# Performance work log

Measured on AMD Instinct MI355X. Metric: run time of the kernel, lower is better.

Reference implementation:

```python
"""Hybrid decoder trunk: interleaved RetNet retention / Griffin RG-LRU token mixers,
each followed by a dense SwiGLU FFN, with Gemma-2 style sandwich RMSNorm.

Layer i uses mixer (i mod 2): even layers = multi-scale retention (chunkwise
recurrent form), odd layers = RG-LRU recurrent block (conv4 + real-gated LRU).

Inputs:
  x            (BATCH, SEQ, D_MODEL) float32 residual stream
  ret_*        retention params stacked over the N_RET retention layers
  lru_*        RG-LRU params stacked over the N_LRU recurrent layers
  norm_g       (DEPTH, 4, D_MODEL) gains: pre-mix, post-mix, pre-ffn, post-ffn
  ffn_w_in     (DEPTH, D_MODEL, 2*D_FF), ffn_w_out (DEPTH, D_FF, D_MODEL)
Output:
  (BATCH, SEQ, D_MODEL)
"""
import jax, jax.numpy as jnp
from jax import lax

D_MODEL = 1024
BATCH = 4
SEQ = 8192
DEPTH = 2

N_MIXERS = 2
N_RET = (DEPTH + 1) // 2
N_LRU = DEPTH // 2

RET_HEADS = D_MODEL // 256
RET_DK = 256
RET_DV = 2 * RET_DK
RET_QK_W = RET_HEADS * RET_DK
RET_V_W = RET_HEADS * RET_DV
RET_CHUNK = 128
ROPE_BASE = 10000.0

LRU_WIDTH = 1536
LRU_BLOCK = 256
LRU_BLOCKS = LRU_WIDTH // LRU_BLOCK
LRU_CONV = 4
LRU_C = 8.0

D_FF = ((8 * D_MODEL // 3 + 255) // 256) * 256

NORM_EPS = 1e-6


def rms_norm(x, g):
    xf = x.astype(jnp.float32)
    y = xf * lax.rsqrt(jnp.mean(xf * xf, axis=-1, keepdims=True) + NORM_EPS)
    return (y * g.astype(jnp.float32)).astype(x.dtype)


def rope(x, pos):
    half = x.shape[-1] // 2
    inv = 1.0 / (ROPE_BASE ** (jnp.arange(half, dtype=jnp.float32) / half))
    ang = pos.astype(jnp.float32)[:, None] * inv[None, :]
    cos = jnp.cos(ang)[None, :, None, :]
    sin = jnp.sin(ang)[None, :, None, :]
    x1, x2 = x[..., :half], x[..., half:]
    return jnp.concatenate([x1 * cos - x2 * sin, x1 * sin + x2 * cos], axis=-1)


def retention_mixer(x, w_in, w_out):
    """Multi-scale retention, chunkwise recurrent form. x: (B, S, D)."""
    B, S, _ = x.shape
    H, DK, DV, C = RET_HEADS, RET_DK, RET_DV, RET_CHUNK
    N = S // C
    proj = x @ w_in
    q, k, v, g = jnp.split(proj, [RET_QK_W, 2 * RET_QK_W, 2 * RET_QK_W + RET_V_W], axis=-1)
    pos = jnp.arange(S)
    q = rope(q.reshape(B, S, H, DK).astype(jnp.float32), pos)
    k = rope(k.reshape(B, S, H, DK).astype(jnp.float32), pos) * (DK ** -0.5)
    v = v.reshape(B, S, H, DV).astype(jnp.float32)

    log_gamma = jnp.log1p(-jnp.exp2(-5.0 - jnp.arange(H, dtype=jnp.float32)))
    idx = jnp.arange(C, dtype=jnp.float32)
    rel = idx[:, None] - idx[None, :]
    causal = rel >= 0
    decay = jnp.where(causal[None],
                      jnp.exp(jnp.where(causal, rel, 0.0)[None] * log_gamma[:, None, None]),
                      0.0)
    q_decay = jnp.exp((idx[:, None] + 1.0) * log_gamma[None, :])
    k_decay = jnp.exp((C - 1.0 - idx[:, None]) * log_gamma[None, :])
    chunk_decay = jnp.exp(C * log_gamma)

    qc = q.reshape(B, N, C, H, DK)
    kc = k.reshape(B, N, C, H, DK)
    vc = v.reshape(B, N, C, H, DV)

    scores = jnp.einsum('bnqhd,bnkhd->bnhqk', qc, kc) * decay[None, None]
    intra = jnp.einsum('bnhqk,bnkhe->bnqhe', scores, vc)

    def step(state, inp):
        qi, ki, vi = inp
        out = jnp.einsum('bchd,bhde->bche', qi, state) * q_decay[None, :, :, None]
        state = state * chunk_decay[None, :, None, None] + jnp.einsum(
            'bchd,bche->bhde', ki * k_decay[None, :, :, None], vi)
        return state, out

    state0 = jnp.zeros((B, H, DK, DV), jnp.float32)
    _, inter = lax.scan(step, state0, (qc.transpose(1, 0, 2, 3, 4),
                                       kc.transpose(1, 0, 2, 3, 4),
                                       vc.transpose(1, 0, 2, 3, 4)))
    o = (intra + inter.transpose(1, 0, 2, 3, 4)).reshape(B, S, H, DV)

    mu = jnp.mean(o, axis=-1, keepdims=True)
    oc = o - mu
    o = oc * lax.rsqrt(jnp.mean(oc * oc, axis=-1, keepdims=True) + NORM_EPS)
    o = o.reshape(B, S, RET_V_W).astype(x.dtype) * jax.nn.silu(g)
    return o @ w_out


def rglru_mixer(x, w_in, conv_w, conv_b, gate_w, gate_b, a_param, w_out):
    """Griffin recurrent block: gelu branch * RG-LRU(conv4(x)). x: (B, S, D)."""
    B, S, _ = x.shape
    proj = x @ w_in
    y_branch, u = jnp.split(proj, 2, axis=-1)
    y_branch = jax.nn.gelu(y_branch, approximate=True)

    u = lax.conv_general_dilated(
        u, conv_w[:, None, :], window_strides=(1,), padding=[(LRU_CONV - 1, 0)],
        dimension_numbers=('NWC', 'WIO', 'NWC'), feature_group_count=LRU_WIDTH) + conv_b

    ub = u.reshape(B, S, LRU_BLOCKS, LRU_BLOCK)
    gates = jnp.einsum('bsnk,gnkj->gbsnj', ub, gate_w) + gate_b[:, None, None]
    gates = jax.nn.sigmoid(gates.astype(jnp.float32)).reshape(2, B, S, LRU_WIDTH)
    r, i = gates[0], gates[1]

    log_a = -LRU_C * r * jax.nn.softplus(-a_param.astype(jnp.float32))
    a = jnp.exp(log_a)
    mult = jnp.sqrt(-jnp.expm1(2.0 * log_a))
    b = mult * (i * u.astype(jnp.float32))

    def combine(lhs, rhs):
        a1, b1 = lhs
        a2, b2 = rhs
        return a1 * a2, a2 * b1 + b2

    _, h = lax.associative_scan(combine, (a, b), axis=1)
    return (h.astype(x.dtype) * y_branch) @ w_out


def swiglu_ffn(x, w_in, w_out):
    gate, up = jnp.split(x @ w_in, 2, axis=-1)
    return (jax.nn.silu(gate) * up) @ w_out


def setup_inputs(seed: int = 0) -> dict:
    key = jax.random.key(seed)
    ks = jax.random.split(key, 16)
    f32 = jnp.float32

    def normal(k, shape, fan_in):
        return jax.random.normal(k, shape, f32) * (fan_in ** -0.5)

    x = jax.random.normal(ks[0], (BATCH, SEQ, D_MODEL), f32)
    ret_w_in = normal(ks[1], (N_RET, D_MODEL, 2 * RET_QK_W + 2 * RET_V_W), D_MODEL)
    ret_w_out = normal(ks[2], (N_RET, RET_V_W, D_MODEL), RET_V_W)
    lru_w_in = normal(ks[3], (N_LRU, D_MODEL, 2 * LRU_WIDTH), D_MODEL)
    lru_conv_w = normal(ks[4], (N_LRU, LRU_CONV, LRU_WIDTH), LRU_CONV)
    lru_conv_b = 0.01 * jax.random.normal(ks[5], (N_LRU, LRU_WIDTH), f32)
    lru_gate_w = normal(ks[6], (N_LRU, 2, LRU_BLOCKS, LRU_BLOCK, LRU_BLOCK), LRU_BLOCK)
    lru_gate_b = 0.01 * jax.random.normal(ks[7], (N_LRU, 2, LRU_BLOCKS, LRU_BLOCK), f32)
    a0 = jax.random.uniform(ks[8], (N_LRU, LRU_WIDTH), f32, minval=0.9, maxval=0.999)
    lru_a_param = jnp.log(a0) - jnp.log1p(-a0)
    lru_w_out = normal(ks[9], (N_LRU, LRU_WIDTH, D_MODEL), LRU_WIDTH)
    norm_g = 1.0 + 0.02 * jax.random.normal(ks[10], (DEPTH, 4, D_MODEL), f32)
    ffn_w_in = normal(ks[11], (DEPTH, D_MODEL, 2 * D_FF), D_MODEL)
    ffn_w_out = normal(ks[12], (DEPTH, D_FF, D_MODEL), D_FF)
    return {"x": x, "ret_w_in": ret_w_in, "ret_w_out": ret_w_out,
            "lru_w_in": lru_w_in, "lru_conv_w": lru_conv_w, "lru_conv_b": lru_conv_b,
            "lru_gate_w": lru_gate_w, "lru_gate_b": lru_gate_b, "lru_a_param": lru_a_param,
            "lru_w_out": lru_w_out, "norm_g": norm_g,
            "ffn_w_in": ffn_w_in, "ffn_w_out": ffn_w_out}


def reference(x, ret_w_in, ret_w_out, lru_w_in, lru_conv_w, lru_conv_b, lru_gate_w,
              lru_gate_b, lru_a_param, lru_w_out, norm_g, ffn_w_in, ffn_w_out):
    for layer in range(DEPTH):
        j = layer // N_MIXERS
        h = rms_norm(x, norm_g[layer, 0])
        if layer % N_MIXERS == 0:
            m = retention_mixer(h, ret_w_in[j], ret_w_out[j])
        else:
            m = rglru_mixer(h, lru_w_in[j], lru_conv_w[j], lru_conv_b[j], lru_gate_w[j],
                            lru_gate_b[j], lru_a_param[j], lru_w_out[j])
        x = x + rms_norm(m, norm_g[layer, 1])
        f = swiglu_ffn(rms_norm(x, norm_g[layer, 2]), ffn_w_in[layer], ffn_w_out[layer])
        x = x + rms_norm(f, norm_g[layer, 3])
    return x
```

## Files before the change

kernel.hip:

```cpp
#include <hip/hip_runtime.h>
#include <hip/hip_cooperative_groups.h>
#include <cstdio>
#include <cstdint>
namespace cg = cooperative_groups;

#ifndef MK_MULTI
#define MK_MULTI 0
#endif

#define LAS __attribute__((address_space(3)))
typedef unsigned short bf16_t;
typedef short bf16x8 __attribute__((ext_vector_type(8)));
typedef short s16x4 __attribute__((ext_vector_type(4)));
typedef float f32x4 __attribute__((ext_vector_type(4)));
typedef float f32x2 __attribute__((ext_vector_type(2)));
typedef unsigned u32x4 __attribute__((ext_vector_type(4)));
typedef unsigned u32x2 __attribute__((ext_vector_type(2)));

constexpr int MTOK = 32768, SEQ = 8192, DM = 1024;
constexpr int DFF = 2816, LW = 1536;
constexpr float EPS = 1e-6f;
constexpr size_t MiB = 1u << 20;
constexpr size_t WS_WRIN = 0, WS_WROUT = 12 * MiB, WS_WLIN = 16 * MiB, WS_WG = 22 * MiB, WS_WLOUT = 23 * MiB + MiB / 2,
                 WS_WFIN = 26 * MiB + MiB / 2, WS_WFOUT = 48 * MiB + MiB / 2;
// ... 7 lines not shown
constexpr int LDS_BYTES = 147456;
constexpr int NPHASE = 19;

__device__ __forceinline__ unsigned cvt_pk_bf16(float lo, float hi) { unsigned r; asm volatile("v_cvt_pk_bf16_f32 %0, %1, %2" : "=v"(r) : "v"(lo), "v"(hi)); return r; }
__device__ __forceinline__ float bf_lo(unsigned w) { return __uint_as_float(w << 16); }
__device__ __forceinline__ float bf_hi(unsigned w) { return __uint_as_float(w & 0xffff0000u); }
__device__ __forceinline__ void store8(bf16_t* p, f32x4 v0, f32x4 v1) {
    u32x4 w; w.x = cvt_pk_bf16(v0[0], v0[1]); w.y = cvt_pk_bf16(v0[2], v0[3]); w.z = cvt_pk_bf16(v1[0], v1[1]); w.w = cvt_pk_bf16(v1[2], v1[3]);
    *(u32x4*)p = w;
}
__device__ __forceinline__ float wave_sum(float v) {
#pragma unroll
    for (int o = 1; o < 64; o <<= 1) v += __shfl_xor(v, o);
    return v;
}
__device__ __forceinline__ float sigmoidf_(float x) { return 1.0f / (1.0f + __expf(-x)); }

namespace pg8 {
constexpr int BM = 256, BK = 64, HALF = 128, HTB = HALF * BK * 2, STAGE_BYTES = 8 * HTB, NXCD = 8, WGM = 8;
__host__ __device__ __forceinline__ int lds_byte(int r, int c) { const int st = (r >> 4) * 2 + (c >> 5), rr = r & 15, cc = c & 31, ob = rr * 64 + cc * 2; return st * 1024 + (ob ^ (((ob >> 9) & 1) << 5)); }
__host__ __device__ __forceinline__ void stage_rc(int b, int& R, int& C) { const int st = b / 1024, sb = b % 1024, swz = sb ^ (((sb >> 9) & 1) << 5); R = (st >> 1) * 16 + swz / 64; C = (st & 1) * 32 + (swz % 64) / 2; }
__host__ __device__ __forceinline__ int perm32(int rho) { const int n = rho >> 4, i = rho & 15; return 8 * (i >> 2) + 4 * n + (i & 3); }

struct Unit { int pm, pn; };
struct Gemm { const bf16_t* A; const bf16_t* Bt; int M, N, K, lda, ldb, npg; size_t goffA; };

struct StaticOrder {
    int nM, nN, nwg, G, c;
    __host__ __device__ void init(int M, int N, int G_, int c_) { nM = M / BM; nN = N / BM; nwg = nM * nN; G = G_; c = c_; }
    __host__ __device__ bool next(int i, Unit& u) const {
        const long L = (long)i * G + c; if (L >= nwg) return false;
        int wgid = (int)L; { const int q = nwg / NXCD, r = nwg % NXCD, xcd = wgid % NXCD, off = wgid / NXCD; wgid = (xcd < r ? xcd * (q + 1) : r * (q + 1) + (xcd - r) * q) + off; }
        const int nig = WGM * nN, gid = wgid / nig, fm = gid * WGM, gsz = (nM - fm) < WGM ? (nM - fm) : WGM;
        u.pm = fm + ((wgid % nig) % gsz); u.pn = (wgid % nig) / gsz; return true;
    }
};

template <class Epi>
__device__ __forceinline__ void gemm_phase(LAS unsigned char* lds, const Gemm g, const StaticOrder& S, const Epi& E) {
    const int tid = threadIdx.x, wid = __builtin_amdgcn_readfirstlane(tid >> 6), lane = tid & 63, wr = wid >> 2, wc = wid & 3, fr = lane & 15, fq = lane >> 4;
    const int K = g.K, nt = K / BK;
    unsigned voffA[2], voffB[2];
#pragma unroll
    for (int i = 0; i < 2; ++i) { int R, C; stage_rc(tid * 16 + i * 8192, R, C); const int Rb = (R & ~31) + perm32(R & 31);
        voffA[i] = (unsigned)(R * g.lda + C) * 2u; voffB[i] = (unsigned)(Rb * g.ldb + C) * 2u; }
    const size_t kstep = (size_t)(BK * 2);
    const size_t hstepA = (size_t)HALF * g.lda * 2, hstepB = (size_t)HALF * g.ldb * 2;
    const size_t tstepA = 2 * hstepA, tstepB = 2 * hstepB;
    const unsigned ldsw = (unsigned)wid * 1024u;
    const int aoff = lds_byte(wr * 64 + fr, fq * 8), boff = lds_byte(wc * 32 + fr, fq * 8);
#define PG8_SA(b, h) (((b) * 2 + (h)) * HTB)
#define PG8_SB(b, h) ((4 + (b) * 2 + (h)) * HTB)
#define PG8_STAGE(bufoff, gbase, voff) do { _Pragma("unroll") for (int _i = 0; _i < 2; ++_i) \
// ... 9 lines not shown
#define PG8_APTR(u) ((const char*)g.A + (size_t)(u).pm * tstepA + (size_t)((u).pn / g.npg) * g.goffA)
#define PG8_BPTR(u) ((const char*)g.Bt + (size_t)(u).pn * tstepB)
    Unit cur, nxt; int ui = 0;
    if (!S.next(0, cur)) return;
    f32x4 acc[2][2][4][2];
#pragma unroll
    for (int a = 0; a < 2; ++a)
#pragma unroll
        for (int b = 0; b < 2; ++b)
#pragma unroll
            for (int m = 0; m < 4; ++m)
#pragma unroll
                for (int n = 0; n < 2; ++n) acc[a][b][m][n] = (f32x4){0.f, 0.f, 0.f, 0.f};
    bf16x8 At[4][2], B0[2][2], B1[2][2];
    const char* cA = PG8_APTR(cur); const char* cB = PG8_BPTR(cur);
    PG8_STAGE(PG8_SB(0, 0), cB, voffB); PG8_STAGE(PG8_SA(0, 0), cA, voffA); PG8_STAGE(PG8_SB(0, 1), cB + hstepB, voffB); PG8_STAGE(PG8_SA(0, 1), cA + hstepA, voffA);
    if (wr == 1) PG8_BAR;
    PG8_WAIT_V(4); PG8_BAR;
    PG8_STAGE(PG8_SB(1, 0), cB + kstep, voffB); PG8_STAGE(PG8_SA(1, 0), cA + kstep, voffA); PG8_STAGE(PG8_SB(1, 1), cB + hstepB + kstep, voffB);
    PG8_WAIT_V(6); PG8_BAR;
    for (;;) {
        const bool has_next = S.next(ui + 1, nxt);
        const char* nA = has_next ? PG8_APTR(nxt) : cA; const char* nB = has_next ? PG8_BPTR(nxt) : cB;
        for (int t = 0; t < nt; t += 2) {
            const bool last = (t == nt - 2);
            const char* a1 = cA + (size_t)(t + 1) * kstep;
            const char* a2 = last ? nA : cA + (size_t)(t + 2) * kstep; const char* b2 = last ? nB : cB + (size_t)(t + 2) * kstep;
            const char* a3 = a2 + kstep; const char* b3 = b2 + kstep;
            PG8_LDB(B0, 0, 0); PG8_SCHED; PG8_LDA(At, 0, 0); PG8_STAGE(PG8_SA(1, 1), a1 + hstepA, voffA);
            PG8_WAIT_L(8); PG8_BAR; PG8_WAIT_L(0); PG8_MMA(0, 0, At, B0); PG8_BAR; PG8_SCHED;
            PG8_LDB(B1, 0, 1); PG8_STAGE(PG8_SB(0, 0), b2, voffB);
            PG8_BAR; PG8_WAIT_L(0); PG8_MMA(0, 1, At, B1); PG8_BAR;
            PG8_LDA(At, 0, 1); PG8_STAGE(PG8_SA(0, 0), a2, voffA);
            PG8_BAR; PG8_WAIT_L(0); PG8_MMA(1, 0, At, B0); PG8_BAR; PG8_SCHED;
            PG8_STAGE(PG8_SB(0, 1), b2 + hstepB, voffB);
            PG8_WAIT_V(6); PG8_BAR; PG8_MMA(1, 1, At, B1); PG8_BAR;
            PG8_LDB(B0, 1, 0); PG8_SCHED; PG8_LDA(At, 1, 0); PG8_STAGE(PG8_SA(0, 1), a2 + hstepA, voffA);
            PG8_WAIT_L(8); PG8_BAR; PG8_WAIT_L(0); PG8_MMA(0, 0, At, B0); PG8_BAR; PG8_SCHED;
            PG8_LDB(B1, 1, 1); PG8_STAGE(PG8_SB(1, 0), b3, voffB);
            PG8_BAR; PG8_WAIT_L(0); PG8_MMA(0, 1, At, B1); PG8_BAR;
            PG8_LDA(At, 1, 1); PG8_STAGE(PG8_SA(1, 0), a3, voffA);
            PG8_BAR; PG8_WAIT_L(0); PG8_MMA(1, 0, At, B0); PG8_BAR; PG8_SCHED;
            PG8_STAGE(PG8_SB(1, 1), b3 + hstepB, voffB);
            PG8_WAIT_V(6); PG8_BAR; PG8_MMA(1, 1, At, B1); PG8_BAR;
        }
        E(acc, cur, wr, wc, fr, fq);
        if (!has_next) break;
#pragma unroll
        for (int a = 0; a < 2; ++a)
#pragma unroll
            for (int b = 0; b < 2; ++b)
#pragma unroll
                for (int m = 0; m < 4; ++m)
#pragma unroll
                    for (int n = 0; n < 2; ++n) acc[a][b][m][n] = (f32x4){0.f, 0.f, 0.f, 0.f};
        cur = nxt; cA = nA; cB = nB; ++ui;
    }
    PG8_WAIT_V(0);
    if (wr == 0) PG8_BAR;
    PG8_BAR;
#undef PG8_SA
#undef PG8_SB
#undef PG8_STAGE
#undef PG8_LDA
#undef PG8_LDB
#undef PG8_MMA
#undef PG8_WAIT_V
#undef PG8_WAIT_L
#undef PG8_BAR
#undef PG8_SCHED
#undef PG8_APTR
#undef PG8_BPTR
}
}
// ... 9 lines not shown
            for (int m = 0; m < 4; ++m) { bf16_t* rowp = O + (size_t)(row0 + ai * 128 + m * 16) * ldc + col0;
#pragma unroll
                for (int bj = 0; bj < 2; ++bj) store8(rowp + bj * 128, acc[ai][bj][m][0], acc[ai][bj][m][1]); }
    }
};
struct EpiRetIn {
    bf16_t *Q, *K, *V, *G;
    __device__ __forceinline__ void operator()(const Acc& acc, const pg8::Unit& u, int wr, int wc, int fr, int fq) const {
        const int row0 = u.pm * 256 + wr * 64 + fr, cl = wc * 32 + 8 * fq;
        if (u.pn < 8) {
            const int head = u.pn & 3; bf16_t* dst = (u.pn < 4 ? Q : K) + head * 256 + cl; const float sc = u.pn < 4 ? 1.0f : 0.0625f;
            float inv[2][4];
#pragma unroll
            for (int n = 0; n < 2; ++n)
#pragma unroll
                for (int j = 0; j < 4; ++j) inv[n][j] = exp2f(-(float)(cl + 4 * n + j) * 0.10381025296523f);
#pragma unroll
            for (int ai = 0; ai < 2; ++ai)
#pragma unroll
                for (int m = 0; m < 4; ++m) { const int row = row0 + ai * 128 + m * 16; const float pos = (float)(row & (SEQ - 1));
                    f32x4 o1[2], o2[2];
#pragma unroll
                    for (int n = 0; n < 2; ++n)
#pragma unroll
                        for (int j = 0; j < 4; ++j) { float t = (pos * inv[n][j]) * 0.15915494309189535f; t = t - floorf(t);
                            const float s = __builtin_amdgcn_sinf(t), c = __builtin_amdgcn_cosf(t);
                            const float x1 = acc[ai][0][m][n][j], x2 = acc[ai][1][m][n][j];
                            o1[n][j] = (x1 * c - x2 * s) * sc; o2[n][j] = (x1 * s + x2 * c) * sc; }
                    bf16_t* rowp = dst + (size_t)row * 1024;
                    store8(rowp, o1[0], o1[1]); store8(rowp + 128, o2[0], o2[1]); }
        } else if (u.pn < 16) {
            bf16_t* dst = V + (u.pn - 8) * 256 + cl;
#pragma unroll
            for (int ai = 0; ai < 2; ++ai)
#pragma unroll
                for (int m = 0; m < 4; ++m) { bf16_t* rowp = dst + (size_t)(row0 + ai * 128 + m * 16) * 2048;
#pragma unroll
                    for (int bj = 0; bj < 2; ++bj) store8(rowp + bj * 128, acc[ai][bj][m][0], acc[ai][bj][m][1]); }
        } else {
            bf16_t* dst = G + (u.pn - 16) * 256 + cl;
#pragma unroll
            for (int ai = 0; ai < 2; ++ai)
#pragma unroll
                for (int m = 0; m < 4; ++m) { bf16_t* rowp = dst + (size_t)(row0 + ai * 128 + m * 16) * 2048;
#pragma unroll
                    for (int bj = 0; bj < 2; ++bj) { f32x4 v[2];
#pragma unroll
                        for (int n = 0; n < 2; ++n)
#pragma unroll
                            for (int j = 0; j < 4; ++j) { const float x = acc[ai][bj][m][n][j]; v[n][j] = x * sigmoidf_(x); }
                        store8(rowp + bj * 128, v[0], v[1]); } }
        }
    }
};
struct EpiSwiglu {
    bf16_t* Hd;
    __device__ __forceinline__ void operator()(const Acc& acc, const pg8::Unit& u, int wr, int wc, int fr, int fq) const {
        const int row0 = u.pm * 256 + wr * 64 + fr, col0 = u.pn * 128 + wc * 32 + 8 * fq;
#pragma unroll
        for (int ai = 0; ai < 2; ++ai)
#pragma unroll
            for (int m = 0; m < 4; ++m) { f32x4 v[2];
#pragma unroll
                for (int n = 0; n < 2; ++n)
#pragma unroll
                    for (int j = 0; j < 4; ++j) { const float gt = acc[ai][0][m][n][j]; v[n][j] = gt * sigmoidf_(gt) * acc[ai][1][m][n][j]; }
                store8(Hd + (size_t)(row0 + ai * 128 + m * 16) * DFF + col0, v[0], v[1]); }
    }
};
struct EpiLruIn {
    bf16_t *Y, *U;
    __device__ __forceinline__ void operator()(const Acc& acc, const pg8::Unit& u, int wr, int wc, int fr, int fq) const {
        const int row0 = u.pm * 256 + wr * 64 + fr; const bool isy = u.pn < 6;
        bf16_t* dst = (isy ? Y : U) + (isy ? u.pn : u.pn - 6) * 256 + wc * 32 + 8 * fq;
#pragma unroll
        for (int ai = 0; ai < 2; ++ai)
#pragma unroll
            for (int m = 0; m < 4; ++m) { bf16_t* rowp = dst + (size_t)(row0 + ai * 128 + m * 16) * LW;
#pragma unroll
                for (int bj = 0; bj < 2; ++bj) { f32x4 v[2];
#pragma unroll
                    for (int n = 0; n < 2; ++n)
#pragma unroll
                        for (int j = 0; j < 4; ++j) { const float x = acc[ai][bj][m][n][j];
                            const float z = 1.5957691216057308f * (x + 0.044715f * x * x * x);
                            v[n][j] = isy ? x * sigmoidf_(z) : x; }
                    store8(rowp + bj * 128, v[0], v[1]); } }
    }
};
struct EpiGates {
    const bf16_t* UC; const float* gate_b; const float* a_param; bf16_t* LA; bf16_t* Bo;
    __device__ __forceinline__ void operator()(const Acc& acc, const pg8::Unit& u, int wr, int wc, int fr, int fq) const {
        const int row0 = u.pm * 256 + wr * 64 + fr, blk = u.pn >> 1, t = u.pn & 1;
#pragma unroll
        for (int n = 0; n < 2; ++n) {
            const int cloc = 128 * t + wc * 32 + 8 * fq + 4 * n, ch0 = 256 * blk + cloc;
            const f32x4 br = *(const f32x4*)(gate_b + blk * 256 + cloc), bi = *(const f32x4*)(gate_b + (6 + blk) * 256 + cloc), ap = *(const f32x4*)(a_param + ch0);
            f32x4 sp;
#pragma unroll
            for (int j = 0; j < 4; ++j) sp[j] = -8.0f * log1pf(__expf(-ap[j]));
#pragma unroll
            for (int ai = 0; ai < 2; ++ai)
// ... 110 lines not shown
                    store8(hr + 512 * h + 8 * lane, v0, v1); } }
        }
    }
}

__device__ __forceinline__ bf16x8 tr_frag(const LAS unsigned char* p0, const LAS unsigned char* p1) {
    const s16x4 a = __builtin_amdgcn_ds_read_tr16_b64_v4i16((LAS s16x4*)p0);
    const s16x4 b = __builtin_amdgcn_ds_read_tr16_b64_v4i16((LAS s16x4*)p1);
    return __builtin_shufflevector(a, b, 0, 1, 2, 3, 4, 5, 6, 7);
}
__device__ __forceinline__ void phase_r1(LAS unsigned char* lds, const bf16_t* Kb, const bf16_t* Vb, bf16_t* ST, int G, int bid) {
    const int tid = threadIdx.x, w = __builtin_amdgcn_readfirstlane(tid >> 6), lane = tid & 63, li = lane & 15, g4 = lane >> 4, q4 = (lane & 15) >> 2, p4 = lane & 3;
    constexpr int KSTR = 544, VSTR = 96;
    LAS unsigned char* LK = lds; LAS unsigned char* LV = lds + 128 * KSTR;
    for (int unit = bid; unit < 256; unit += G) {
        const int b = unit >> 6, h = (unit >> 4) & 3, es = unit & 15, bh = unit >> 4;
        const float lg2 = log2f(1.0f - exp2f(-5.0f - (float)h));
        const float cd = exp2f(128.0f * lg2);
        const bf16_t* kbase = Kb + (size_t)(b * SEQ) * 1024 + h * 256;
        const bf16_t* vbase = Vb + (size_t)(b * SEQ) * 2048 + h * 512 + es * 32;
        const int vrow = tid >> 2, vc = tid & 3;
        const float kd = exp2f((float)(127 - vrow) * lg2);
        f32x4 S[2][2];
#pragma unroll
        for (int i = 0; i < 2; ++i)
#pragma unroll
            for (int j = 0; j < 2; ++j) S[i][j] = (f32x4){0.f, 0.f, 0.f, 0.f};
        u32x4 kr[2][8], vr[2];
#define R1_LOAD(buf, n_) do { const size_t ro_ = (size_t)(n_) * 128; \
        _Pragma("unroll") for (int i = 0; i < 8; ++i) { const int piece = tid + 512 * i; kr[buf][i] = *(const u32x4*)(kbase + (ro_ + (piece >> 5)) * 1024 + (piece & 31) * 8); } \
        vr[buf] = *(const u32x4*)(vbase + (ro_ + vrow) * 2048 + vc * 8); } while (0)
// ... 15 lines not shown
            _Pragma("unroll") for (int dt = 0; dt < 2; ++dt) _Pragma("unroll") for (int et = 0; et < 2; ++et) S[dt][et] = __builtin_amdgcn_mfma_f32_16x16x32_bf16(af[dt], bfr[et], S[dt][et], 0, 0, 0); } \
    } while (0)
        R1_LOAD(0, 0); R1_LOAD(1, 1);
        for (int n = 0; n < 62; n += 2) { R1_STEP(0, n); R1_STEP(1, n + 1); }
        R1_STORE(31);
        __syncthreads();
#undef R1_LOAD
#undef R1_STORE
#undef R1_STEP
    }
}

struct R2Unit { int r, bh, np, b, h, row0, nst; float lg2; };
__device__ __forceinline__ bool r2_decode(int i, int G, int bid, R2Unit& u) {
    const int unit = bid + G * i; if (unit >= 2048) return false;
    u.r = (unit >> 8) & 3; const int rest = (unit & 255) | ((unit >> 10) << 8); u.bh = rest >> 5; u.np = rest & 31; u.b = u.bh >> 2; u.h = u.bh & 3;
    u.row0 = u.b * SEQ + u.np * 256 + u.r * 64; u.nst = (u.np > 0 ? 4 : 0) + u.r + 1; u.lg2 = log2f(1.0f - exp2f(-5.0f - (float)u.h)); return true;
}
__device__ __forceinline__ void phase_r2(LAS unsigned char* lds, const bf16_t* Qb, const bf16_t* Kb, const bf16_t* Vb, bf16_t* Gb, const bf16_t* ST, int G, int bid, bf16_t* Gout, int rowmask) {
    const int tid = threadIdx.x, w = __builtin_amdgcn_readfirstlane(tid >> 6), lane = tid & 63, li = lane & 15, g4 = lane >> 4, q4 = (lane & 15) >> 2, p4 = lane & 3;
    constexpr int QSTR = 528, VSTR = 1056, PSTR = 144, SSTR = 144;
    LAS unsigned char* LQ = lds; LAS unsigned char* LK = lds + 33792; LAS unsigned char* LV = LK + 33792; LAS unsigned char* LP = LV + 67584; LAS unsigned char* LS = LK;
    R2Unit cu, nu; int ui = 0, cs = 0;
    if (!r2_decode(0, G, bid, cu)) return;
    u32x4 pf[12];
    f32x4 acc[4][4];
    const unsigned voV = (unsigned)((tid >> 6) * 4096 + (tid & 63) * 16), voK = (unsigned)((tid >> 5) * 2048 + (tid & 31) * 16), voS = (unsigned)((tid >> 3) * 512 + (tid & 7) * 16);
#define R2_PREFETCH(u_, s_) do { const int nstS_ = (u_).np > 0 ? 4 : 0; \
        if ((s_) < nstS_) { const char* stb = (const char*)(ST + ((size_t)((u_).bh * 32 + (u_).np) * 512) * 256 + (s_) * 64); \
            _Pragma("unroll") for (int i = 0; i < 8; ++i) pf[i] = *(const u32x4*)(stb + (size_t)i * 32768 + voS); } \
        else { const int key0 = (u_).b * SEQ + (u_).np * 256 + ((s_) - nstS_) * 64; \
// ... 97 lines not shown
            __syncthreads();
            LAS f32x2* red = (LAS f32x2*)LP;
            if (g4 == 0) {
#pragma unroll
                for (int it = 0; it < 4; ++it) red[(16 * it + li) * 8 + w] = (f32x2){s1[it], s2[it]};
            }
            __syncthreads();
#pragma unroll
            for (int it = 0; it < 4; ++it) { float a1 = 0.f, a2 = 0.f;
#pragma unroll
                for (int k = 0; k < 8; ++k) { const f32x2 t = red[(16 * it + li) * 8 + k]; a1 += t[0]; a2 += t[1]; }
                const float mu = a1 * (1.0f / 512.0f); const float var = fmaxf(a2 * (1.0f / 512.0f) - mu * mu, 0.0f); const float rstd = rsqrtf(var + EPS);
                bf16_t* grow = Gb + (size_t)(cu.row0 + 16 * it + li) * 2048 + cu.h * 512 + 64 * w + 4 * g4;
#pragma unroll
                for (int et = 0; et < 4; ++et) { const u32x2 gw2 = *(const u32x2*)(grow + 16 * et);
                    const float o0 = (acc[et][it][0] - mu) * rstd * bf_lo(gw2.x), o1 = (acc[et][it][1] - mu) * rstd * bf_hi(gw2.x);
                    const float o2 = (acc[et][it][2] - mu) * rstd * bf_lo(gw2.y), o3 = (acc[et][it][3] - mu) * rstd * bf_hi(gw2.y);
                    u32x2 o; o.x = cvt_pk_bf16(o0, o1); o.y = cvt_pk_bf16(o2, o3);
                    *(u32x2*)(Gout + (size_t)((cu.row0 + 16 * it + li) & rowmask) * 2048 + cu.h * 512 + 64 * w + 4 * g4 + 16 * et) = o; }
                asm volatile("" ::: "memory");
            }
            if (!have_next) break;
            ++ui;
        }
        cu = nu; cs = ns;
    }
#undef R2_PREFETCH
    __syncthreads();
}

__device__ __forceinline__ void unpack8(const u32x4 w, float* f) { f[0] = bf_lo(w.x); f[1] = bf_hi(w.x); f[2] = bf_lo(w.y); f[3] = bf_hi(w.y); f[4] = bf_lo(w.z); f[5] = bf_hi(w.z); f[6] = bf_lo(w.w); f[7] = bf_hi(w.w); }
__device__ __forceinline__ void phase_conv(const bf16_t* U, const float* cw, const float* cb, bf16_t* UC, int G, int bid) {
// ... 42 lines not shown
        float h0 = 0.f, h1 = 0.f;
        const f32x2* hp = Hc + (size_t)(b * 128) * 768 + cp; const f32x2* lp = Lc + (size_t)(b * 128) * 768 + cp;
        int cc = 0;
        for (; cc + 8 <= c; cc += 8) { f32x2 hh[8], ll[8];
#pragma unroll
            for (int k = 0; k < 8; ++k) { hh[k] = hp[(size_t)(cc + k) * 768]; ll[k] = lp[(size_t)(cc + k) * 768]; }
#pragma unroll
            for (int k = 0; k < 8; ++k) { h0 = __expf(ll[k][0]) * h0 + hh[k][0]; h1 = __expf(ll[k][1]) * h1 + hh[k][1]; } }
        for (; cc < c; ++cc) { const f32x2 hh = hp[(size_t)cc * 768], ll = lp[(size_t)cc * 768]; h0 = __expf(ll[0]) * h0 + hh[0]; h1 = __expf(ll[1]) * h1 + hh[1]; }
        const size_t base = (size_t)bc * 64 * LW + 2 * cp;
        for (int t0 = 0; t0 < 64; t0 += 16) { unsigned la[16], bb[16], yy[16];
#pragma unroll
            for (int k = 0; k < 16; ++k) { const size_t o = base + (size_t)(t0 + k) * LW; la[k] = *(const unsigned*)(LA + o); bb[k] = *(const unsigned*)(Bv + o); yy[k] = *(const unsigned*)(Y + o); }
#pragma unroll
            for (int k = 0; k < 16; ++k) { h0 = __expf(bf_lo(la[k])) * h0 + bf_lo(bb[k]); h1 = __expf(bf_hi(la[k])) * h1 + bf_hi(bb[k]);
                *(unsigned*)(Y + base + (size_t)(t0 + k) * LW) = cvt_pk_bf16(h0 * bf_lo(yy[k]), h1 * bf_hi(yy[k])); } }
    }
}

#define XB_TMO      128
#define XB_XCNT(j)  (256  + 64 * (j))
#define XB_XSUB(j)  (1280 + 64 * (j))
#define XB_XGEN(j)  (2304 + 64 * (j))
#define XB_TOP      3328
#define XB_TOPGEN   3392
#define XCD_BAR_WORDS 3456
#define XB_SPIN_CAP (1u << 20)
__device__ __forceinline__ unsigned xb_ld(unsigned* p)              { return __hip_atomic_load(p, __ATOMIC_RELAXED, __HIP_MEMORY_SCOPE_AGENT); }
__device__ __forceinline__ unsigned xb_add(unsigned* p, unsigned v) { return __hip_atomic_fetch_add(p, v, __ATOMIC_RELAXED, __HIP_MEMORY_SCOPE_AGENT); }
__device__ __forceinline__ unsigned xb_xcc_id() { return (unsigned)__builtin_amdgcn_s_getreg((3 << 11) | 20) & 0xFu; }
#define XB_SPIN(cond, bar) do { unsigned _sp = 0; while (cond) { __builtin_amdgcn_s_sleep(1); \
// ... 65 lines not shown
    volatile LAS unsigned* bst = (volatile LAS unsigned*)(lds + LDS_BYTES - 64);
    if (tid == 0) { bst[0] = 0u; bst[1] = 0u; }
    __syncthreads();
    XcdBarrier xbar; xbar.bar = (unsigned*)(ws + WS_SCAN); xbar.x = 0; xbar.st = bst;
    if (a.coop) xbar = xcd_barrier_post((unsigned*)(ws + WS_SCAN), bst);
#ifndef PHMASK
#define PHMASK 0x7ffff
#endif
#define IN(k) (((PHMASK >> (k)) & 1) && lo <= (k) && (k) < hi)
#define SEAM(k) do { if (a.coop && IN((k) + 1)) { if ((k) == 0) grid.sync(); else xcd_barrier(xbar); } } while (0)
#ifndef REPMASK
#define REPMASK 0
#endif
#define REP(k, stmt) do { stmt; if ((REPMASK >> (k)) & 1) { stmt; } } while (0)
    pg8::StaticOrder S;
    if (IN(0)) { REP(0, phase_prologue(a, lds, gw, NGW, wave, lane)); SEAM(0); }
    if (IN(1)) { pg8::Gemm g{H, (const bf16_t*)(ws + WS_WRIN), MTOK, 6144, 1024, 1024, 1024, 1 << 20, 0}; S.init(MTOK, 6144, G, bid);
        EpiRetIn E{Qb, Kb, Vb, Gb}; REP(1, pg8::gemm_phase(lds, g, S, E)); SEAM(1); }
    if (IN(2)) { REP(2, phase_r1(lds, Kb, Vb, ST, G, bid)); SEAM(2); }
    if (IN(3)) { if ((REPMASK >> 3) & 1) phase_r2(lds, Qb, Kb, Vb, Gb, ST, G, bid, H, 16383); phase_r2(lds, Qb, Kb, Vb, Gb, ST, G, bid, Gb, 0x7fffffff); SEAM(3); }
    if (IN(4)) { pg8::Gemm g{Gb, (const bf16_t*)(ws + WS_WROUT), MTOK, 1024, 2048, 2048, 2048, 1 << 20, 0}; S.init(MTOK, 1024, G, bid);
        EpiPlain E{H, 1024}; REP(4, pg8::gemm_phase(lds, g, S, E)); SEAM(4); }
    if (IN(5)) { phase_norm_res(x, H, ng + 1 * DM, ng + 2 * DM, a.out, H, gw, NGW, lane); SEAM(5); }
    if (IN(6)) { pg8::Gemm g{H, (const bf16_t*)(ws + WS_WFIN), MTOK, 5632, 1024, 1024, 1024, 1 << 20, 0}; S.init(MTOK, 5632, G, bid);
        EpiSwiglu E{(bf16_t*)(ws + WS_HID0)}; REP(6, pg8::gemm_phase(lds, g, S, E)); SEAM(6); }
    if (IN(7)) { pg8::Gemm g{(const bf16_t*)(ws + WS_HID0), (const bf16_t*)(ws + WS_WFOUT), MTOK, 1024, DFF, DFF, DFF, 1 << 20, 0}; S.init(MTOK, 1024, G, bid);
        EpiPlain E{H, 1024}; REP(7, pg8::gemm_phase(lds, g, S, E)); SEAM(7); }
    if (IN(8)) { phase_norm_res(a.out, H, ng + 3 * DM, ng + 4 * DM, a.out, H, gw, NGW, lane); SEAM(8); }
    if (IN(9)) { pg8::Gemm g{H, (const bf16_t*)(ws + WS_WLIN), MTOK, 3072, 1024, 1024, 1024, 1 << 20, 0}; S.init(MTOK, 3072, G, bid);
        EpiLruIn E{Y, U}; REP(9, pg8::gemm_phase(lds, g, S, E)); SEAM(9); }
    if (IN(10)) { REP(10, phase_conv(U, conv_w, conv_b, UC, G, bid)); SEAM(10); }
    if (IN(11)) { pg8::Gemm g{UC, (const bf16_t*)(ws + WS_WG), MTOK, 3072, 256, LW, 256, 2, 512}; S.init(MTOK, 3072, G, bid);
        EpiGates E{UC, gate_b, a_param, LA, Bv}; REP(11, pg8::gemm_phase(lds, g, S, E)); SEAM(11); }
    if (IN(12)) { REP(12, phase_scan1(LA, Bv, Hc, Lc, G, bid)); SEAM(12); }
    if (IN(13)) { phase_scan2(LA, Bv, Hc, Lc, Y, G, bid); SEAM(13); }
    if (IN(14)) { pg8::Gemm g{Y, (const bf16_t*)(ws + WS_WLOUT), MTOK, 1024, LW, LW, LW, 1 << 20, 0}; S.init(MTOK, 1024, G, bid);
        EpiPlain E{H, 1024}; REP(14, pg8::gemm_phase(lds, g, S, E)); SEAM(14); }
    if (IN(15)) { phase_norm_res(a.out, H, ng + 5 * DM, ng + 6 * DM, a.out, H, gw, NGW, lane); SEAM(15); }
    if (IN(16)) { pg8::Gemm g{H, (const bf16_t*)(ws + WS_WFIN) + (size_t)5632 * 1024, MTOK, 5632, 1024, 1024, 1024, 1 << 20, 0}; S.init(MTOK, 5632, G, bid);
        EpiSwiglu E{(bf16_t*)(ws + WS_HID1)}; REP(16, pg8::gemm_phase(lds, g, S, E)); SEAM(16); }
    if (IN(17)) { pg8::Gemm g{(const bf16_t*)(ws + WS_HID1), (const bf16_t*)(ws + WS_WFOUT) + (size_t)1024 * DFF, MTOK, 1024, DFF, DFF, DFF, 1 << 20, 0}; S.init(MTOK, 1024, G, bid);
        EpiPlain E{H, 1024}; REP(17, pg8::gemm_phase(lds, g, S, E)); SEAM(17); }
    if (IN(18)) { phase_norm_res(a.out, H, ng + 7 * DM, nullptr, a.out, H, gw, NGW, lane); }
    if (((REPMASK >> 19) & 1) && a.coop) { for (int i = 0; i < 18; ++i) grid.sync(); }
#undef IN
#undef SEAM
}

extern "C" void kernel_launch(void* const* d_in, const int* in_sizes, int n_in, void* d_out, int out_size, void* d_ws, size_t ws_size, hipStream_t stream) {
    static int grid = 0;
    if (grid == 0) {
        if (n_in != 13 || out_size != MTOK * DM || ws_size < WS_NEED) { fprintf(stderr, "kernel_launch: unexpected shapes (n_in %d out %d ws %zu)\n", n_in, out_size, ws_size); grid = -1; return; }
        int dev = 0, cus = 0, per_cu = 0;
        hipGetDevice(&dev); hipDeviceGetAttribute(&cus, hipDeviceAttributeMultiprocessorCount, dev);
        hipFuncSetAttribute((const void*)fwd_megakernel, hipFuncAttributeMaxDynamicSharedMemorySize, LDS_BYTES);
        hipOccupancyMaxActiveBlocksPerMultiprocessor(&per_cu, (const void*)fwd_megakernel, 512, LDS_BYTES);
        if (per_cu < 1) { fprintf(stderr, "kernel_launch: occupancy query says %d blocks per CU\n", per_cu); per_cu = 1; }
        (void)hipGetLastError();
// ... 18 lines not shown
```

Measured before the change: 3.190 ms.

## Restructure GEMM pipeline, move gate activations into consumers, remap retention units per XCD

Adds a new GEMM main-loop schedule (SP2) that loads both B halves and issues two MMAs per barrier pair, and adds epilogue barrier alignment between tiles. The SiLU/GELU gate activations move out of the GEMM epilogues into the retention normalization and the LRU scan output, so the intermediate gate buffers now hold pre-activation values. Retention work units are remapped so each XCD handles contiguous batch-head blocks, sigmoid switches to hardware exp2/rcp intrinsics, and lane ids are recomputed with mbcnt. The intent is fewer barriers per k-step, less epilogue arithmetic, and better L2 locality. The cost is more pending loads and register pressure in the GEMM loop, and some duplicated activation math in consumers.

After: 2.904 ms. 9.0% less time.

```diff
diff --git a/kernel.hip b/kernel.hip
--- a/kernel.hip
+++ b/kernel.hip
@@ -45,7 +45,8 @@
     for (int o = 1; o < 64; o <<= 1) v += __shfl_xor(v, o);
     return v;
 }
-__device__ __forceinline__ float sigmoidf_(float x) { return 1.0f / (1.0f + __expf(-x)); }
+__device__ __forceinline__ int lane_id_fresh() { return (int)__builtin_amdgcn_mbcnt_hi(~0u, __builtin_amdgcn_mbcnt_lo(~0u, 0u)); }
+__device__ __forceinline__ float sigmoidf_(float x) { return __builtin_amdgcn_rcpf(1.0f + __builtin_amdgcn_exp2f(-1.4426950408889634f * x)); }
 
 namespace pg8 {
 constexpr int BM = 256, BK = 64, HALF = 128, HTB = HALF * BK * 2, STAGE_BYTES = 8 * HTB, NXCD = 8, WGM = 8;
@@ -67,7 +68,7 @@
     }
 };
 
-template <class Epi>
+template <class Epi, bool ALIGN_EPI = true, bool SP2 = true>
 __device__ __forceinline__ void gemm_phase(LAS unsigned char* lds, const Gemm g, const StaticOrder& S, const Epi& E) {
     const int tid = threadIdx.x, wid = __builtin_amdgcn_readfirstlane(tid >> 6), lane = tid & 63, wr = wid >> 2, wc = wid & 3, fr = lane & 15, fq = lane >> 4;
     const int K = g.K, nt = K / BK;
@@ -107,11 +108,19 @@
                 for (int n = 0; n < 2; ++n) acc[a][b][m][n] = (f32x4){0.f, 0.f, 0.f, 0.f};
     bf16x8 At[4][2], B0[2][2], B1[2][2];
     const char* cA = PG8_APTR(cur); const char* cB = PG8_BPTR(cur);
-    PG8_STAGE(PG8_SB(0, 0), cB, voffB); PG8_STAGE(PG8_SA(0, 0), cA, voffA); PG8_STAGE(PG8_SB(0, 1), cB + hstepB, voffB); PG8_STAGE(PG8_SA(0, 1), cA + hstepA, voffA);
-    if (wr == 1) PG8_BAR;
-    PG8_WAIT_V(4); PG8_BAR;
-    PG8_STAGE(PG8_SB(1, 0), cB + kstep, voffB); PG8_STAGE(PG8_SA(1, 0), cA + kstep, voffA); PG8_STAGE(PG8_SB(1, 1), cB + hstepB + kstep, voffB);
-    PG8_WAIT_V(6); PG8_BAR;
+    if constexpr (SP2) {
+        PG8_STAGE(PG8_SB(0, 0), cB, voffB); PG8_STAGE(PG8_SB(0, 1), cB + hstepB, voffB); PG8_STAGE(PG8_SA(0, 0), cA, voffA); PG8_STAGE(PG8_SA(0, 1), cA + hstepA, voffA);
+        if (wr == 1) PG8_BAR;
+        PG8_WAIT_V(2); PG8_BAR;
+        PG8_STAGE(PG8_SB(1, 0), cB + kstep, voffB); PG8_STAGE(PG8_SA(1, 0), cA + kstep, voffA); PG8_STAGE(PG8_SB(1, 1), cB + hstepB + kstep, voffB);
+        PG8_WAIT_V(6); PG8_BAR;
+    } else {
+        PG8_STAGE(PG8_SB(0, 0), cB, voffB); PG8_STAGE(PG8_SA(0, 0), cA, voffA); PG8_STAGE(PG8_SB(0, 1), cB + hstepB, voffB); PG8_STAGE(PG8_SA(0, 1), cA + hstepA, voffA);
+        if (wr == 1) PG8_BAR;
+        PG8_WAIT_V(4); PG8_BAR;
+        PG8_STAGE(PG8_SB(1, 0), cB + kstep, voffB); PG8_STAGE(PG8_SA(1, 0), cA + kstep, voffA); PG8_STAGE(PG8_SB(1, 1), cB + hstepB + kstep, voffB);
+        PG8_WAIT_V(6); PG8_BAR;
+    }
     for (;;) {
         const bool has_next = S.next(ui + 1, nxt);
         const char* nA = has_next ? PG8_APTR(nxt) : cA; const char* nB = has_next ? PG8_BPTR(nxt) : cB;
@@ -120,6 +129,16 @@
             const char* a1 = cA + (size_t)(t + 1) * kstep;
             const char* a2 = last ? nA : cA + (size_t)(t + 2) * kstep; const char* b2 = last ? nB : cB + (size_t)(t + 2) * kstep;
             const char* a3 = a2 + kstep; const char* b3 = b2 + kstep;
+            if constexpr (SP2) {
+            PG8_LDB(B0, 0, 0); PG8_LDB(B1, 0, 1); PG8_SCHED; PG8_LDA(At, 0, 0); PG8_STAGE(PG8_SA(1, 1), a1 + hstepA, voffA);
+            PG8_WAIT_V(8); PG8_WAIT_L(0); PG8_BAR; PG8_MMA(0, 0, At, B0); PG8_MMA(0, 1, At, B1); PG8_BAR; PG8_SCHED;
+            PG8_LDA(At, 0, 1); PG8_STAGE(PG8_SB(0, 0), b2, voffB); PG8_STAGE(PG8_SB(0, 1), b2 + hstepB, voffB); PG8_STAGE(PG8_SA(0, 0), a2, voffA);
+            PG8_WAIT_V(8); PG8_WAIT_L(0); PG8_BAR; PG8_MMA(1, 0, At, B0); PG8_MMA(1, 1, At, B1); PG8_BAR; PG8_SCHED;
+            PG8_LDB(B0, 1, 0); PG8_LDB(B1, 1, 1); PG8_SCHED; PG8_LDA(At, 1, 0); PG8_STAGE(PG8_SA(0, 1), a2 + hstepA, voffA);
+            PG8_WAIT_V(8); PG8_WAIT_L(0); PG8_BAR; PG8_MMA(0, 0, At, B0); PG8_MMA(0, 1, At, B1); PG8_BAR; PG8_SCHED;
+            PG8_LDA(At, 1, 1); PG8_STAGE(PG8_SB(1, 0), b3, voffB); PG8_STAGE(PG8_SB(1, 1), b3 + hstepB, voffB); PG8_STAGE(PG8_SA(1, 0), a3, voffA);
+            PG8_WAIT_V(8); PG8_WAIT_L(0); PG8_BAR; PG8_MMA(1, 0, At, B0); PG8_MMA(1, 1, At, B1); PG8_BAR; PG8_SCHED;
+            } else {
             PG8_LDB(B0, 0, 0); PG8_SCHED; PG8_LDA(At, 0, 0); PG8_STAGE(PG8_SA(1, 1), a1 + hstepA, voffA);
             PG8_WAIT_L(8); PG8_BAR; PG8_WAIT_L(0); PG8_MMA(0, 0, At, B0); PG8_BAR; PG8_SCHED;
             PG8_LDB(B1, 0, 1); PG8_STAGE(PG8_SB(0, 0), b2, voffB);
@@ -136,7 +155,9 @@
             PG8_BAR; PG8_WAIT_L(0); PG8_MMA(1, 0, At, B0); PG8_BAR; PG8_SCHED;
             PG8_STAGE(PG8_SB(1, 1), b3 + hstepB, voffB);
             PG8_WAIT_V(6); PG8_BAR; PG8_MMA(1, 1, At, B1); PG8_BAR;
+            }
         }
+        if constexpr (ALIGN_EPI) { if (wr == 0) PG8_BAR; }
         E(acc, cur, wr, wc, fr, fq);
         if (!has_next) break;
 #pragma unroll
@@ -148,9 +169,10 @@
 #pragma unroll
                     for (int n = 0; n < 2; ++n) acc[a][b][m][n] = (f32x4){0.f, 0.f, 0.f, 0.f};
         cur = nxt; cA = nA; cB = nB; ++ui;
+        if constexpr (ALIGN_EPI) { if (wr == 1) PG8_BAR; }
     }
     PG8_WAIT_V(0);
-    if (wr == 0) PG8_BAR;
+    if constexpr (!ALIGN_EPI) { if (wr == 0) PG8_BAR; }
     PG8_BAR;
 #undef PG8_SA
 #undef PG8_SB
@@ -190,7 +212,7 @@
 #pragma unroll
             for (int n = 0; n < 2; ++n)
 #pragma unroll
-                for (int j = 0; j < 4; ++j) inv[n][j] = exp2f(-(float)(cl + 4 * n + j) * 0.10381025296523f);
+                for (int j = 0; j < 4; ++j) inv[n][j] = __builtin_amdgcn_exp2f(-(float)(cl + 4 * n + j) * 0.10381025296523f);
 #pragma unroll
             for (int ai = 0; ai < 2; ++ai)
 #pragma unroll
@@ -220,12 +242,7 @@
 #pragma unroll
                 for (int m = 0; m < 4; ++m) { bf16_t* rowp = dst + (size_t)(row0 + ai * 128 + m * 16) * 2048;
 #pragma unroll
-                    for (int bj = 0; bj < 2; ++bj) { f32x4 v[2];
-#pragma unroll
-                        for (int n = 0; n < 2; ++n)
-#pragma unroll
-                            for (int j = 0; j < 4; ++j) { const float x = acc[ai][bj][m][n][j]; v[n][j] = x * sigmoidf_(x); }
-                        store8(rowp + bj * 128, v[0], v[1]); } }
+                    for (int bj = 0; bj < 2; ++bj) store8(rowp + bj * 128, acc[ai][bj][m][0], acc[ai][bj][m][1]); }
         }
     }
 };
@@ -254,14 +271,7 @@
 #pragma unroll
             for (int m = 0; m < 4; ++m) { bf16_t* rowp = dst + (size_t)(row0 + ai * 128 + m * 16) * LW;
 #pragma unroll
-                for (int bj = 0; bj < 2; ++bj) { f32x4 v[2];
-#pragma unroll
-                    for (int n = 0; n < 2; ++n)
-#pragma unroll
-                        for (int j = 0; j < 4; ++j) { const float x = acc[ai][bj][m][n][j];
-                            const float z = 1.5957691216057308f * (x + 0.044715f * x * x * x);
-                            v[n][j] = isy ? x * sigmoidf_(z) : x; }
-                    store8(rowp + bj * 128, v[0], v[1]); } }
+                for (int bj = 0; bj < 2; ++bj) store8(rowp + bj * 128, acc[ai][bj][m][0], acc[ai][bj][m][1]); }
     }
 };
 struct EpiGates {
@@ -402,7 +412,7 @@
     constexpr int KSTR = 544, VSTR = 96;
     LAS unsigned char* LK = lds; LAS unsigned char* LV = lds + 128 * KSTR;
     for (int unit = bid; unit < 256; unit += G) {
-        const int b = unit >> 6, h = (unit >> 4) & 3, es = unit & 15, bh = unit >> 4;
+        const int xcd_ = unit & 7, j_ = unit >> 3, bh = xcd_ * 2 + (j_ >> 4), es = j_ & 15, b = bh >> 2, h = bh & 3;
         const float lg2 = log2f(1.0f - exp2f(-5.0f - (float)h));
         const float cd = exp2f(128.0f * lg2);
         const bf16_t* kbase = Kb + (size_t)(b * SEQ) * 1024 + h * 256;
@@ -448,7 +458,10 @@
 struct R2Unit { int r, bh, np, b, h, row0, nst; float lg2; };
 __device__ __forceinline__ bool r2_decode(int i, int G, int bid, R2Unit& u) {
     const int unit = bid + G * i; if (unit >= 2048) return false;
-    u.r = (unit >> 8) & 3; const int rest = (unit & 255) | ((unit >> 10) << 8); u.bh = rest >> 5; u.np = rest & 31; u.b = u.bh >> 2; u.h = u.bh & 3;
+    const int w_ = unit % G, i_ = unit / G, xcd_ = w_ & 7, j_ = w_ >> 3;
+    int rest = (i_ * 64 + xcd_ * 8 + (j_ >> 2)) & 511; u.r = (j_ + i_) & 3;
+    if (G != 256) { u.r = (unit >> 8) & 3; rest = (unit & 255) | ((unit >> 10) << 8); }
+    u.bh = rest >> 5; u.np = rest & 31; u.b = u.bh >> 2; u.h = u.bh & 3;
     u.row0 = u.b * SEQ + u.np * 256 + u.r * 64; u.nst = (u.np > 0 ? 4 : 0) + u.r + 1; u.lg2 = log2f(1.0f - exp2f(-5.0f - (float)u.h)); return true;
 }
 __device__ __forceinline__ void phase_r2(LAS unsigned char* lds, const bf16_t* Qb, const bf16_t* Kb, const bf16_t* Vb, bf16_t* Gb, const bf16_t* ST, int G, int bid, bf16_t* Gout, int rowmask) {
@@ -576,8 +589,9 @@
                 bf16_t* grow = Gb + (size_t)(cu.row0 + 16 * it + li) * 2048 + cu.h * 512 + 64 * w + 4 * g4;
 #pragma unroll
                 for (int et = 0; et < 4; ++et) { const u32x2 gw2 = *(const u32x2*)(grow + 16 * et);
-                    const float o0 = (acc[et][it][0] - mu) * rstd * bf_lo(gw2.x), o1 = (acc[et][it][1] - mu) * rstd * bf_hi(gw2.x);
-                    const float o2 = (acc[et][it][2] - mu) * rstd * bf_lo(gw2.y), o3 = (acc[et][it][3] - mu) * rstd * bf_hi(gw2.y);
+                    const float g0 = bf_lo(gw2.x), g1 = bf_hi(gw2.x), g2 = bf_lo(gw2.y), g3 = bf_hi(gw2.y);
+                    const float o0 = (acc[et][it][0] - mu) * rstd * g0 * sigmoidf_(g0), o1 = (acc[et][it][1] - mu) * rstd * g1 * sigmoidf_(g1);
+                    const float o2 = (acc[et][it][2] - mu) * rstd * g2 * sigmoidf_(g2), o3 = (acc[et][it][3] - mu) * rstd * g3 * sigmoidf_(g3);
                     u32x2 o; o.x = cvt_pk_bf16(o0, o1); o.y = cvt_pk_bf16(o2, o3);
                     *(u32x2*)(Gout + (size_t)((cu.row0 + 16 * it + li) & rowmask) * 2048 + cu.h * 512 + 64 * w + 4 * g4 + 16 * et) = o; }
                 asm volatile("" ::: "memory");
@@ -650,7 +664,9 @@
             for (int k = 0; k < 16; ++k) { const size_t o = base + (size_t)(t0 + k) * LW; la[k] = *(const unsigned*)(LA + o); bb[k] = *(const unsigned*)(Bv + o); yy[k] = *(const unsigned*)(Y + o); }
 #pragma unroll
             for (int k = 0; k < 16; ++k) { h0 = __expf(bf_lo(la[k])) * h0 + bf_lo(bb[k]); h1 = __expf(bf_hi(la[k])) * h1 + bf_hi(bb[k]);
-                *(unsigned*)(Y + base + (size_t)(t0 + k) * LW) = cvt_pk_bf16(h0 * bf_lo(yy[k]), h1 * bf_hi(yy[k])); } }
+                const float y0 = bf_lo(yy[k]), y1 = bf_hi(yy[k]);
+                const float z0 = 1.5957691216057308f * (y0 + 0.044715f * y0 * y0 * y0), z1 = 1.5957691216057308f * (y1 + 0.044715f * y1 * y1 * y1);
+                *(unsigned*)(Y + base + (size_t)(t0 + k) * LW) = cvt_pk_bf16(h0 * y0 * sigmoidf_(z0), h1 * y1 * sigmoidf_(z1)); } }
     }
 }
 
@@ -746,34 +762,34 @@
 #endif
 #define REP(k, stmt) do { stmt; if ((REPMASK >> (k)) & 1) { stmt; } } while (0)
     pg8::StaticOrder S;
-    if (IN(0)) { REP(0, phase_prologue(a, lds, gw, NGW, wave, lane)); SEAM(0); }
+    if (IN(0)) { REP(0, phase_prologue(a, lds, gw, NGW, wave, lane_id_fresh())); SEAM(0); }
     if (IN(1)) { pg8::Gemm g{H, (const bf16_t*)(ws + WS_WRIN), MTOK, 6144, 1024, 1024, 1024, 1 << 20, 0}; S.init(MTOK, 6144, G, bid);
         EpiRetIn E{Qb, Kb, Vb, Gb}; REP(1, pg8::gemm_phase(lds, g, S, E)); SEAM(1); }
     if (IN(2)) { REP(2, phase_r1(lds, Kb, Vb, ST, G, bid)); SEAM(2); }
     if (IN(3)) { if ((REPMASK >> 3) & 1) phase_r2(lds, Qb, Kb, Vb, Gb, ST, G, bid, H, 16383); phase_r2(lds, Qb, Kb, Vb, Gb, ST, G, bid, Gb, 0x7fffffff); SEAM(3); }
     if (IN(4)) { pg8::Gemm g{Gb, (const bf16_t*)(ws + WS_WROUT), MTOK, 1024, 2048, 2048, 2048, 1 << 20, 0}; S.init(MTOK, 1024, G, bid);
         EpiPlain E{H, 1024}; REP(4, pg8::gemm_phase(lds, g, S, E)); SEAM(4); }
-    if (IN(5)) { phase_norm_res(x, H, ng + 1 * DM, ng + 2 * DM, a.out, H, gw, NGW, lane); SEAM(5); }
+    if (IN(5)) { phase_norm_res(x, H, ng + 1 * DM, ng + 2 * DM, a.out, H, gw, NGW, lane_id_fresh()); SEAM(5); }
     if (IN(6)) { pg8::Gemm g{H, (const bf16_t*)(ws + WS_WFIN), MTOK, 5632, 1024, 1024, 1024, 1 << 20, 0}; S.init(MTOK, 5632, G, bid);
         EpiSwiglu E{(bf16_t*)(ws + WS_HID0)}; REP(6, pg8::gemm_phase(lds, g, S, E)); SEAM(6); }
     if (IN(7)) { pg8::Gemm g{(const bf16_t*)(ws + WS_HID0), (const bf16_t*)(ws + WS_WFOUT), MTOK, 1024, DFF, DFF, DFF, 1 << 20, 0}; S.init(MTOK, 1024, G, bid);
         EpiPlain E{H, 1024}; REP(7, pg8::gemm_phase(lds, g, S, E)); SEAM(7); }
-    if (IN(8)) { phase_norm_res(a.out, H, ng + 3 * DM, ng + 4 * DM, a.out, H, gw, NGW, lane); SEAM(8); }
+    if (IN(8)) { phase_norm_res(a.out, H, ng + 3 * DM, ng + 4 * DM, a.out, H, gw, NGW, lane_id_fresh()); SEAM(8); }
     if (IN(9)) { pg8::Gemm g{H, (const bf16_t*)(ws + WS_WLIN), MTOK, 3072, 1024, 1024, 1024, 1 << 20, 0}; S.init(MTOK, 3072, G, bid);
         EpiLruIn E{Y, U}; REP(9, pg8::gemm_phase(lds, g, S, E)); SEAM(9); }
     if (IN(10)) { REP(10, phase_conv(U, conv_w, conv_b, UC, G, bid)); SEAM(10); }
     if (IN(11)) { pg8::Gemm g{UC, (const bf16_t*)(ws + WS_WG), MTOK, 3072, 256, LW, 256, 2, 512}; S.init(MTOK, 3072, G, bid);
-        EpiGates E{UC, gate_b, a_param, LA, Bv}; REP(11, pg8::gemm_phase(lds, g, S, E)); SEAM(11); }
+        EpiGates E{UC, gate_b, a_param, LA, Bv}; REP(11, (pg8::gemm_phase<EpiGates, true, false>(lds, g, S, E))); SEAM(11); }
     if (IN(12)) { REP(12, phase_scan1(LA, Bv, Hc, Lc, G, bid)); SEAM(12); }
     if (IN(13)) { phase_scan2(LA, Bv, Hc, Lc, Y, G, bid); SEAM(13); }
     if (IN(14)) { pg8::Gemm g{Y, (const bf16_t*)(ws + WS_WLOUT), MTOK, 1024, LW, LW, LW, 1 << 20, 0}; S.init(MTOK, 1024, G, bid);
         EpiPlain E{H, 1024}; REP(14, pg8::gemm_phase(lds, g, S, E)); SEAM(14); }
-    if (IN(15)) { phase_norm_res(a.out, H, ng + 5 * DM, ng + 6 * DM, a.out, H, gw, NGW, lane); SEAM(15); }
+    if (IN(15)) { phase_norm_res(a.out, H, ng + 5 * DM, ng + 6 * DM, a.out, H, gw, NGW, lane_id_fresh()); SEAM(15); }
     if (IN(16)) { pg8::Gemm g{H, (const bf16_t*)(ws + WS_WFIN) + (size_t)5632 * 1024, MTOK, 5632, 1024, 1024, 1024, 1 << 20, 0}; S.init(MTOK, 5632, G, bid);
         EpiSwiglu E{(bf16_t*)(ws + WS_HID1)}; REP(16, pg8::gemm_phase(lds, g, S, E)); SEAM(16); }
     if (IN(17)) { pg8::Gemm g{(const bf16_t*)(ws + WS_HID1), (const bf16_t*)(ws + WS_WFOUT) + (size_t)1024 * DFF, MTOK, 1024, DFF, DFF, DFF, 1 << 20, 0}; S.init(MTOK, 1024, G, bid);
         EpiPlain E{H, 1024}; REP(17, pg8::gemm_phase(lds, g, S, E)); SEAM(17); }
-    if (IN(18)) { phase_norm_res(a.out, H, ng + 7 * DM, nullptr, a.out, H, gw, NGW, lane); }
+    if (IN(18)) { phase_norm_res(a.out, H, ng + 7 * DM, nullptr, a.out, H, gw, NGW, lane_id_fresh()); }
     if (((REPMASK >> 19) & 1) && a.coop) { for (int i = 0; i < 18; ++i) grid.sync(); }
 #undef IN
 #undef SEAM
```
